# Performance work log

Hardware: AMD Instinct MI355X
Metric: run time of the kernel (lower is better)

Reference implementation:

```python
import math
import jax, jax.numpy as jnp
from jax import lax

D_MODEL = 1024
BATCH = 2
SEQ = 16384
DEPTH = 2
DEC_BATCH = 16
DEC_SEQ = 2048

HEAD_DIM = 64
N_EVEN = (DEPTH + 1) // 2
N_ODD = DEPTH // 2
DA_HEADS = 4
DA_VDIM = 2 * HEAD_DIM
DA_QK = DA_HEADS * 2 * HEAD_DIM
DA_V = DA_HEADS * DA_VDIM
HY_CH = D_MODEL // 2
HY_ORDER = 2
HY_BANDS = 8
HY_EMB = 1 + 2 * HY_BANDS
HY_HIDDEN = 64
HY_FAST_DECAY = 0.3
HY_SLOW_DECAY = 1.5
HY_TARGET = 1e-2
EVEN_IN = 2 * DA_QK + DA_V + 3 * HY_CH
EVEN_OUT = DA_V + HY_CH
NA_HEADS = 8
GRID_W = 64
NA_ROWS_MAX = 8
NA_COLS = 16
NA_W = NA_HEADS * HEAD_DIM
WG_HEADS = 8
WG_KV_HEADS = 2
WG_WINDOW = 128
WG_BLOCK = 128
WG_Q = WG_HEADS * HEAD_DIM
WG_KV = WG_KV_HEADS * HEAD_DIM
ODD_IN = 3 * NA_W + WG_Q + 2 * WG_KV
ODD_OUT = NA_W + WG_Q
T5_BUCKETS = 32
T5_MAX_DIST = 128
T5_HEADS = 8
N_MEM = 256
MEM_HEADS = 4
MEM_W = MEM_HEADS * HEAD_DIM
D_FF = 4 * D_MODEL
Q_BLOCK = 128
EPS = 1e-6
NEG_INF = -1e30


def rms_f32(x, g):
    xf = x.astype(jnp.float32)
    return xf * lax.rsqrt(jnp.mean(xf * xf, axis=-1, keepdims=True) + EPS) * g.astype(jnp.float32)


def rmsnorm(x, g):
    return rms_f32(x, g).astype(x.dtype)


def t5_bucket(rel):
    half = T5_BUCKETS // 2
    exact = half // 2
    n = jnp.abs(rel)
    nf = jnp.maximum(n, 1).astype(jnp.float32)
    large = exact + (jnp.log(nf / exact) / math.log(T5_MAX_DIST / exact) * (half - exact)).astype(jnp.int32)
    large = jnp.minimum(large, half - 1)
    return jnp.where(rel > 0, half, 0) + jnp.where(n < exact, n, large)


def lambda_init(layer):
    return 0.8 - 0.6 * math.exp(-0.3 * layer)


def diff_attention(q, k, v, lam, q_gain, k_gain, sub_gain, t5_table, lam_init):
    B, L = q.shape[:2]
    nb = L // Q_BLOCK
    q = rms_f32(q, q_gain) * (HEAD_DIM ** -0.5)
    k = rms_f32(k, k_gain)
    v = v.astype(jnp.float32)
    lf = lam.astype(jnp.float32)
    lam_val = jnp.exp(jnp.sum(lf[0] * lf[1])) - jnp.exp(jnp.sum(lf[2] * lf[3])) + lam_init
    qb = jnp.moveaxis(q.reshape(B, nb, Q_BLOCK, DA_HEADS, 2, HEAD_DIM), 1, 0)
    kpos = jnp.arange(L, dtype=jnp.int32)
    table = t5_table.astype(jnp.float32)

    def block(args):
        i, qi = args
        qpos = i * Q_BLOCK + jnp.arange(Q_BLOCK, dtype=jnp.int32)
        bias = table[t5_bucket(kpos[None, :] - qpos[:, None])]
        bias = jnp.transpose(bias, (2, 0, 1)).reshape(DA_HEADS, 2, Q_BLOCK, L)
        s = jnp.einsum('bqhmd,bkhmd->bhmqk', qi, k) + bias[None]
        p = jax.nn.softmax(s, axis=-1)
        a = p[:, :, 0] - lam_val * p[:, :, 1]
        return jnp.einsum('bhqk,bkhd->bqhd', a, v)

    o = lax.map(block, (jnp.arange(nb, dtype=jnp.int32), qb))
    o = jnp.moveaxis(o, 0, 1).reshape(B, L, DA_HEADS, DA_VDIM)
    o = rms_f32(o, sub_gain) * (1.0 - lam_init)
    return o.reshape(B, L, DA_V)


def hyena_filters(L, w1, b1, freq, w2, b2, w3):
    t_idx = jnp.arange(L, dtype=jnp.float32)
    t01 = t_idx / max(L - 1, 1)
    w = 2.0 * math.pi * t_idx / L
    f = jnp.linspace(1e-4, HY_BANDS - 1, HY_BANDS, dtype=jnp.float32)
    ang = w[:, None] * f[None, :]
    z = jnp.concatenate([t01[:, None], jnp.cos(ang), -jnp.sin(ang)], axis=-1)
    fr = freq.astype(jnp.float32)
    h = jnp.sin(fr[0] * (z @ w1.astype(jnp.float32) + b1.astype(jnp.float32)))
    h = jnp.sin(fr[1] * (h @ w2.astype(jnp.float32) + b2.astype(jnp.float32)))
    h = (h @ w3.astype(jnp.float32)).reshape(L, HY_ORDER, 2, HY_CH)
    min_decay = math.log(HY_TARGET) / HY_SLOW_DECAY
    max_decay = math.log(HY_TARGET) / HY_FAST_DECAY
    deltas = jnp.abs(jnp.linspace(min_decay, max_decay, HY_CH, dtype=jnp.float32))
    h = h * jnp.exp(-t01[:, None] * deltas[None, :])[:, None, None, :]
    fwd, bwd = h[:, :, 0], h[:, :, 1]
    k2 = jnp.concatenate([fwd, jnp.zeros((1, HY_ORDER, HY_CH), jnp.float32), bwd[1:][::-1]], axis=0)
    k2 = k2 / jnp.sum(jnp.abs(k2), axis=0, keepdims=True)
    return jnp.fft.rfft(k2, n=2 * L, axis=0)


def hyena_mixer(u, conv_w, conv_b, skip, kf):
    L = u.shape[1]
    up = jnp.pad(u, ((0, 0), (1, 1), (0, 0)))
    uc = up[:, :-2] * conv_w[0] + up[:, 1:-1] * conv_w[1] + up[:, 2:] * conv_w[2] + conv_b
    v, x1, x2 = jnp.split(uc.astype(jnp.float32), 3, axis=-1)
    sk = skip.astype(jnp.float32)
    z = v
    for o, gate in enumerate((x1, x2)):
        zc = jnp.fft.irfft(jnp.fft.rfft(z, n=2 * L, axis=1) * kf[:, o][None], n=2 * L, axis=1)[:, :L]
        z = gate * (zc + sk[o] * z)
    return z


def neighbourhood_attention(q, k, v, q_gain, k_gain, rpb):
    B, L = q.shape[:2]
    rows = L // GRID_W
    kr = min(NA_ROWS_MAX, rows)
    q = rms_f32(q, q_gain) * (HEAD_DIM ** -0.5)
    k = rms_f32(k, k_gain).reshape(B, rows, GRID_W, NA_HEADS, HEAD_DIM)
    v = v.astype(jnp.float32).reshape(B, rows, GRID_W, NA_HEADS, HEAD_DIM)
    qr = jnp.moveaxis(q.reshape(B, rows, GRID_W, NA_HEADS, HEAD_DIM), 1, 0)
    cols = jnp.arange(GRID_W, dtype=jnp.int32)
    c_start = jnp.clip(cols - NA_COLS // 2, 0, GRID_W - NA_COLS)
    idx_c = c_start[:, None] + jnp.arange(NA_COLS, dtype=jnp.int32)[None, :]
    dc = idx_c - cols[:, None] + (NA_COLS - 1)
    rpb_f = rpb.astype(jnp.float32)

    def row(args):
        r, qi = args
        r_start = jnp.clip(r - kr // 2, 0, rows - kr)
        kg = lax.dynamic_slice_in_dim(k, r_start, kr, axis=1)[:, :, idx_c]
        vg = lax.dynamic_slice_in_dim(v, r_start, kr, axis=1)[:, :, idx_c]
        dr = r_start + jnp.arange(kr, dtype=jnp.int32) - r + (NA_ROWS_MAX - 1)
        bias = rpb_f[:, dr[None, :, None], dc[:, None, :]]
        s = jnp.einsum('bchd,bicjhd->bhcij', qi, kg) + bias[None]
        p = jax.nn.softmax(s.reshape(B, NA_HEADS, GRID_W, kr * NA_COLS), axis=-1).reshape(s.shape)
        return jnp.einsum('bhcij,bicjhd->bchd', p, vg)

    o = lax.map(row, (jnp.arange(rows, dtype=jnp.int32), qr))
    return jnp.moveaxis(o, 0, 1).reshape(B, L, NA_W)


def window_gqa(q, k, v, q_gain, k_gain, sink, t5_table):
    B, L = q.shape[:2]
    nb = L // WG_BLOCK
    grp = WG_HEADS // WG_KV_HEADS
    q = (rms_f32(q, q_gain) * (HEAD_DIM ** -0.5)).reshape(B, nb, WG_BLOCK, WG_KV_HEADS, grp, HEAD_DIM)
    k = rms_f32(k, k_gain)
    v = v.astype(jnp.float32)

    def band(t):
        tp = jnp.pad(t, ((0, 0), (WG_BLOCK, WG_BLOCK), (0, 0), (0, 0)))
        tp = tp.reshape(B, nb + 2, WG_BLOCK, WG_KV_HEADS, HEAD_DIM)
        return jnp.concatenate([tp[:, :-2], tp[:, 1:-1], tp[:, 2:]], axis=2)

    kb, vb = band(k), band(v)
    qi = jnp.arange(WG_BLOCK, dtype=jnp.int32)
    ki = jnp.arange(3 * WG_BLOCK, dtype=jnp.int32)
    rel = ki[None, :] - WG_BLOCK - qi[:, None]
    bias = t5_table.astype(jnp.float32)[t5_bucket(rel)]
    bias = jnp.transpose(bias, (2, 0, 1)).reshape(WG_KV_HEADS, grp, WG_BLOCK, 3 * WG_BLOCK)
    kpos = jnp.arange(nb, dtype=jnp.int32)[:, None] * WG_BLOCK - WG_BLOCK + ki[None, :]
    valid = (jnp.abs(rel) <= WG_WINDOW)[None] & ((kpos >= 0) & (kpos < L))[:, None, :]
    s = jnp.einsum('bnqgrd,bnkgd->bngrqk', q, kb) + bias[None, None]
    s = jnp.where(valid[None, :, None, None], s, NEG_INF)
    sink_l = jnp.broadcast_to(sink.astype(jnp.float32).reshape(WG_KV_HEADS, grp, 1, 1), s.shape[:-1] + (1,))
    p = jax.nn.softmax(jnp.concatenate([s, sink_l], axis=-1), axis=-1)[..., :-1]
    o = jnp.einsum('bngrqk,bnkgd->bnqgrd', p, vb)
    return o.reshape(B, L, WG_Q)


def memory_attention(x, mem, norm_g, mem_norm_g, wq, wkv, wo, qg, kg):
    B, L, _ = x.shape
    M = mem.shape[1]
    h = rmsnorm(x, norm_g)
    m = rmsnorm(mem, mem_norm_g)
    q = rms_f32((h @ wq).reshape(B, L, MEM_HEADS, HEAD_DIM), qg) * (HEAD_DIM ** -0.5)
    kv = (m @ wkv).reshape(B, M, 2, MEM_HEADS, HEAD_DIM)
    k = rms_f32(kv[:, :, 0], kg)
    v = kv[:, :, 1].astype(jnp.float32)
    p = jax.nn.softmax(jnp.einsum('blhd,bmhd->bhlm', q, k), axis=-1)
    o = jnp.einsum('bhlm,bmhd->blhd', p, v).reshape(B, L, MEM_W)
    return o.astype(x.dtype) @ wo


def sq_relu_mlp(x, g, w1, w2):
    h = rmsnorm(x, g) @ w1
    return jnp.square(jax.nn.relu(h)) @ w2


def trunk(x, mem, t5_table, norm_mix, norm_mem, norm_memkv, norm_mlp,
          w_in_even, da_q_gain, da_k_gain, da_lambda, da_sub_gain,
          hy_conv_w, hy_conv_b, hy_w1, hy_b1, hy_freq, hy_w2, hy_b2, hy_w3, hy_skip, w_out_even,
          w_in_odd, na_q_gain, na_k_gain, na_rpb, wg_q_gain, wg_k_gain, wg_sink, w_out_odd,
          mem_wq, mem_wkv, mem_wo, mem_q_gain, mem_k_gain, mlp_w1, mlp_w2):
    B, L, _ = x.shape
    for layer in range(DEPTH):
        h = rmsnorm(x, norm_mix[layer])
        if layer % 2 == 0:
            j = layer // 2
            proj = h @ w_in_even[j]
            qa, ka, va, ub = jnp.split(proj, [DA_QK, 2 * DA_QK, 2 * DA_QK + DA_V], axis=-1)
            oa = diff_attention(qa.reshape(B, L, DA_HEADS, 2, HEAD_DIM),
                                ka.reshape(B, L, DA_HEADS, 2, HEAD_DIM),
                                va.reshape(B, L, DA_HEADS, DA_VDIM),
                                da_lambda[j], da_q_gain[j], da_k_gain[j], da_sub_gain[j],
                                t5_table, lambda_init(layer))
            kf = hyena_filters(L, hy_w1[j], hy_b1[j], hy_freq[j], hy_w2[j], hy_b2[j], hy_w3[j])
            ob = hyena_mixer(ub, hy_conv_w[j], hy_conv_b[j], hy_skip[j], kf)
            mix = jnp.concatenate([oa, ob], axis=-1).astype(x.dtype) @ w_out_even[j]
        else:
            j = layer // 2
            proj = h @ w_in_odd[j]
            qc, kc, vc, qd, kd, vd = jnp.split(
                proj, [NA_W, 2 * NA_W, 3 * NA_W, 3 * NA_W + WG_Q, 3 * NA_W + WG_Q + WG_KV], axis=-1)
            oc = neighbourhood_attention(qc.reshape(B, L, NA_HEADS, HEAD_DIM),
# ... rest of the reference not shown
```

## Files before the change

kernel.hip:

```cpp
#include <hip/hip_runtime.h>
#include <hip/hip_cooperative_groups.h>
#include <cstdio>
namespace cg = cooperative_groups;

#define DI __device__ __forceinline__
#define PROBE 0
typedef unsigned short bf16_t;
using bf16x8 = __attribute__((ext_vector_type(8))) short;
using s16x4 = __attribute__((ext_vector_type(4))) short;
using f32x4 = __attribute__((ext_vector_type(4))) float;
#define MFMA16(a, b, c) __builtin_amdgcn_mfma_f32_16x16x32_bf16((a), (b), (c), 0, 0, 0)

constexpr int NTHR = 512;
constexpr int T_ALL = 65536;
constexpr int T_P = 32768;
constexpr int LP = 16384, LS = 2048;
constexpr int DM = 1024;
constexpr float EPS = 1e-6f;
constexpr float LOG2E = 1.4426950408889634f;
constexpr float QSCALE = 0.125f * 1.4426950408889634f;
constexpr int SMEM_BYTES = 144 * 1024;
constexpr size_t MiB = (size_t)1 << 20;

constexpr size_t WS_XB = 0;
// ... 146 lines not shown
#pragma unroll
      for (int r = 0; r < 4; ++r) {
        float ss = 0.f;
#pragma unroll
        for (int n = 0; n < 4; ++n) ss += acc[m][n][r] * acc[m][n][r];
        ss = row16_sum(ss);
        const float sc = rsqrtf(ss * (1.0f / 64.0f) + EPS);
        bf16_t* d = sg.dst + (size_t)(rbase + 16 * m + r) * sg.ld + sg.col + l16;
#pragma unroll
        for (int n = 0; n < 4; ++n) d[16 * n] = f2bf(acc[m][n][r] * sc * gn[n]);
      }
      __builtin_amdgcn_sched_barrier(0);
    }
  } else if (sg.type == SEG_CHM || sg.type == SEG_CHMEM) {
#pragma unroll
    for (int m = 0; m < 8; ++m) {
#pragma unroll
      for (int n = 0; n < 4; ++n) {
        const int row = rbase + 16 * m; const int ch = sg.col + l16 + 16 * n;
        size_t off;
        if (sg.type == SEG_CHM) off = chm_index(sg.CH, row, ch);
        else off = ((size_t)((row >> 8) * 256 + ch) << 8) + (row & 255);
        uint2 v; v.x = pack2(acc[m][n][0], acc[m][n][1]); v.y = pack2(acc[m][n][2], acc[m][n][3]);
        *(uint2*)(sg.dst + off) = v;
      }
      __builtin_amdgcn_sched_barrier(0);
    }
  } else {
    float* Cs = (float*)shm;
    const int rr = tid >> 5, c4 = (tid & 31) * 4;
#pragma unroll 1
    for (int half = 0; half < 2; ++half) {
      if ((wc >> 1) == half) {
#pragma unroll
        for (int m = 0; m < 8; ++m)
#pragma unroll
          for (int n = 0; n < 4; ++n)
#pragma unroll
            for (int r = 0; r < 4; ++r) Cs[(128 * wr + 16 * m + 4 * g + r) * 132 + 64 * (wc & 1) + 16 * n + l16] = acc[m][n][r];
      }
      __syncthreads();
      const int cg = sg.col + 128 * half + c4;
      if (sg.type == SEG_MLP1) {
#pragma unroll 4
        for (int it = 0; it < 16; ++it) {
          const int lr = it * 16 + rr; const int row = m0 + lr;
          f32x4 v = *(const f32x4*)(Cs + lr * 132 + c4);
          v[0] = fmaxf(v[0], 0.f); v[1] = fmaxf(v[1], 0.f); v[2] = fmaxf(v[2], 0.f); v[3] = fmaxf(v[3], 0.f);
          uint2 u; u.x = pack2(v[0] * v[0], v[1] * v[1]); u.y = pack2(v[2] * v[2], v[3] * v[3]);
          *(uint2*)(sg.dst + (size_t)row * sg.ld + cg) = u;
        }
      } else {
#pragma unroll 1
        for (int it0 = 0; it0 < 16; it0 += 8) {
          f32x4 xv[8];
#pragma unroll
          for (int k = 0; k < 8; ++k) {
            const int row = m0 + (it0 + k) * 16 + rr;
            const float* xo;
            if (sg.xin0) xo = (row < T_P) ? sg.xin0 + (size_t)row * DM : sg.xin1 + (size_t)(row - T_P) * DM;
            else xo = sg.xout + (size_t)row * DM;
            xv[k] = *(const f32x4*)(xo + cg);
          }
#pragma unroll
          for (int k = 0; k < 8; ++k) {
            const int lr = (it0 + k) * 16 + rr; const int row = m0 + lr;
            f32x4 v = *(const f32x4*)(Cs + lr * 132 + c4);
            v += xv[k];
            *(f32x4*)(sg.xout + (size_t)row * DM + cg) = v;
            if (sg.xb) { uint2 u; u.x = pack2(v[0], v[1]); u.y = pack2(v[2], v[3]); *(uint2*)(sg.xb + (size_t)row * DM + cg) = u; }
            if (sg.rs_out) {
              float ss = v[0] * v[0] + v[1] * v[1] + v[2] * v[2] + v[3] * v[3];
              ss = row16_sum(ss); ss += __shfl_xor(ss, 16);
              if ((tid & 31) == 0) atomicAdd(sg.rs_out + row, ss);
            }
          }
        }
      }
      __syncthreads();
    }
  }
}

enum { AM_MEM = 0, AM_DIFF = 1, AM_WG = 2, AM_NA = 3 };
constexpr int ATT_LUT_OFS = 73728;
constexpr int ATT_O0_OFS = 77824;

template <int VD, int MODE>
DI void attn_core(char* smem, const bf16_t* Q, int ldq, const bf16_t* K, int ldk, const bf16_t* Vt, int ldv,
                  int qpos0, int kbeg, int kend, int nrows, float sink_l2, float (&O)[2][VD / 16][4]) {
  constexpr int NDB = VD / 16;
  constexpr int STAGE = 8192 + VD * 128;
  constexpr int NL = 1 + VD / 64;
  extern __shared__ __attribute__((aligned(16))) char shm[];
  const int tid = opaque((int)threadIdx.x), lane = tid & 63, wave = tid >> 6;
  const int l16 = lane & 15, g = lane >> 4;
  const float* lut = (const float*)(smem + ATT_LUT_OFS);
  bf16x8 qf[2][2];
#pragma unroll
  for (int qb = 0; qb < 2; ++qb)
#pragma unroll
    for (int kk = 0; kk < 2; ++kk) qf[qb][kk] = *(const bf16x8*)(Q + (size_t)(32 * wave + 16 * qb + l16) * ldq + 32 * kk + 8 * g);
  float m[2] = {-1e30f, -1e30f}, l[2] = {0.f, 0.f};
#pragma unroll
  for (int qb = 0; qb < 2; ++qb)
#pragma unroll
    for (int db = 0; db < NDB; ++db)
#pragma unroll
      for (int r = 0; r < 4; ++r) O[qb][db][r] = 0.f;
  const int wq0 = qpos0 + 32 * wave;
  const int srow = 8 * wave + (lane >> 3);
  const int schunk = (lane & 7) ^ (lane >> 3);
#define ATT_ISSUE(k0_, st_) do { \
    __builtin_amdgcn_global_load_lds((const unsigned*)(K + (size_t)((k0_) + srow) * ldk + 8 * schunk), (__attribute__((address_space(3))) unsigned*)(shm + (st_) * STAGE + wave * 1024), 16, 0, 0); \
    __builtin_amdgcn_global_load_lds((const unsigned*)(Vt + (size_t)(srow) * ldv + (k0_) + 8 * schunk), (__attribute__((address_space(3))) unsigned*)(shm + (st_) * STAGE + 8192 + wave * 1024), 16, 0, 0); \
    if (VD == 128) __builtin_amdgcn_global_load_lds((const unsigned*)(Vt + (size_t)(srow + 64) * ldv + (k0_) + 8 * schunk), (__attribute__((address_space(3))) unsigned*)(shm + (st_) * STAGE + 8192 + 8192 + wave * 1024), 16, 0, 0); } while (0)
  const int ntile = (kend - kbeg) >> 6;
  ATT_ISSUE(kbeg, 0);
  if (ntile > 1) { ATT_ISSUE(kbeg + 64, 1); asm volatile("s_waitcnt vmcnt(%0)" :: "n"(NL) : "memory"); }
  else asm volatile("s_waitcnt vmcnt(0)" ::: "memory");
  __builtin_amdgcn_s_barrier();
  int it = 0, st = 0;
  for (int k0 = kbeg; k0 < kend; k0 += 64, ++it) {
    { const int st2 = (st >= 1) ? st - 1 : 2; if (it + 2 < ntile) ATT_ISSUE(k0 + 128, st2); }
    const char* Ks = shm + st * STAGE; const char* Vs = Ks + 8192;
    bool active = true;
    if (MODE == AM_WG) active = !(k0 + 63 < wq0 - 128 || k0 > wq0 + 31 + 128);
    int na_rs = 0; const int qr = wq0 >> 6, kr = k0 >> 6;
    if (MODE == AM_NA) { na_rs = min(max(qr - 4, 0), nrows - 8); active = (kr >= na_rs && kr < na_rs + 8); }
    if (active) {
      f32x4 S[2][4];
#pragma unroll
      for (int kb = 0; kb < 4; ++kb) {
        bf16x8 kf0 = *(const bf16x8*)(Ks + (16 * kb + l16) * 128 + ((g ^ (l16 & 7)) << 4));
        bf16x8 kf1 = *(const bf16x8*)(Ks + (16 * kb + l16) * 128 + (((4 + g) ^ (l16 & 7)) << 4));
#pragma unroll
        for (int qb = 0; qb < 2; ++qb) {
          f32x4 z = (f32x4){0.f, 0.f, 0.f, 0.f};
          z = MFMA16(kf0, qf[qb][0], z);
          S[qb][kb] = MFMA16(kf1, qf[qb][1], z);
        }
      }
      float coff = 0.f;
      bool lut_tile = false;
      if (MODE == AM_DIFF) {
        if (k0 + 63 - wq0 <= -128) coff = lut[0];
        else if (k0 - (wq0 + 31) >= 128) coff = lut[256];
        else lut_tile = true;
      }
#pragma unroll
      for (int qb = 0; qb < 2; ++qb) {
        const int q = wq0 + 16 * qb + l16;
        if ((MODE == AM_DIFF && lut_tile) || MODE == AM_WG) {
#pragma unroll
          for (int kb = 0; kb < 4; ++kb)
#pragma unroll
            for (int r = 0; r < 4; ++r) {
              const int rel = k0 + 16 * kb + 4 * g + r - q;
              const int rc = min(max(rel, -128), 128);
              float s = S[qb][kb][r] + lut[rc + 128];
              if (MODE == AM_WG && (rel > 128 || rel < -128)) s = -1e30f;
              S[qb][kb][r] = s;
            }
        } else if (MODE == AM_NA) {
          const int qc = q & 63;
          const int cs = min(max(qc - 8, 0), 48);
// ... 564 lines not shown
  const float tl = (float)t / (float)L;
  float a = t01 * w1[j] + b1[j];
#pragma unroll
  for (int k = 0; k < 8; ++k) {
    const float fk = 1e-4f + (float)k * ((7.0f - 1e-4f) / 7.0f);
    const float rev = tl * fk;
    a += cos_rev(rev) * w1[(1 + k) * 64 + j] - sin_rev(rev) * w1[(9 + k) * 64 + j];
  }
  const float h1 = sin_rev(fr[j] * a * 0.15915494309189535f);
  float a2 = b2[j];
  for (int i = 0; i < 64; ++i) a2 += __shfl(h1, i) * w2[i * 64 + j];
  dst[(size_t)j * L + t] = f2bf(sin_rev(fr[64 + j] * a2 * 0.15915494309189535f));
}

constexpr int PREP_NW = 768 + 256 + 576 + 256 + 64 + 64 + 128 + 128 + 64 + 64 + 1024 + 1024 + 1024 + 1024;
constexpr int PREP_T_ROWS = PREP_NW;
constexpr int PREP_T_MEM = PREP_T_ROWS + 8192;
constexpr int PREP_T_H2 = PREP_T_MEM + 576;
constexpr int PREP_T_MISC = PREP_T_H2 + 2304;
constexpr int PREP_TOTAL = PREP_T_MISC + 1;

DI void phase_prep(char* smem, const Params& p) {
  const int tid = threadIdx.x, wave = tid >> 6;
#pragma unroll 1
  for (int task = blockIdx.x; task < PREP_TOTAL; task += gridDim.x) {
    if (task < PREP_NW) {
      int t = task, id = 0;
      for (; id < 14; ++id) { WMat m = get_wmat(p, id); int n = (m.K >> 6) * (m.N >> 6); if (t < n) break; t -= n; }
      WMat m = get_wmat(p, id);
      prep_wtile(smem, m, t);
    } else if (task < PREP_T_MEM) {
      const int row = (task - PREP_T_ROWS) * 8 + wave;
      const float* src = (row < T_P) ? p.in[0] + (size_t)row * DM : p.in[1] + (size_t)(row - T_P) * DM;
      float* RS = (float*)(p.ws + WS_MISC + MS_RS);
      prep_row(src, (bf16_t*)(p.ws + WS_XB) + (size_t)row * DM, RS + row);
      if ((tid & 63) < 5) RS[(size_t)(1 + (tid & 63)) * T_ALL + row] = 0.f;
    } else if (task < PREP_T_H2) {
      const int row = (task - PREP_T_MEM) * 8 + wave;
      const float* src = (row < 512) ? p.in[2] + (size_t)row * DM : p.in[3] + (size_t)(row - 512) * DM;
      prep_row(src, (bf16_t*)(p.ws + WS_R1) + (size_t)row * DM, (float*)(p.ws + WS_MISC + MS_RSM) + row);
    } else if (task < PREP_T_MISC) {
      const int t = (task - PREP_T_H2) * 8 + wave;
      if (t < LP) prep_h2(p, LP, t, (bf16_t*)(p.ws + WS_MISC + MS_H2P));
      else prep_h2(p, LS, t - LP, (bf16_t*)(p.ws + WS_MISC + MS_H2S));
    } else {
      float* lut = (float*)(p.ws + WS_MISC + MS_LUT);
      for (int i = tid; i < 8 * 257; i += NTHR) {
        const int hh = i / 257, rel = (i % 257) - 128;
        const int n = rel < 0 ? -rel : rel;
        int bkt;
        if (n < 8) bkt = n; else { bkt = 2 + (31 - __clz(n * n)); if (bkt > 15) bkt = 15; }
        if (rel > 0) bkt += 16;
        lut[i] = p.in[4][bkt * 8 + hh] * LOG2E;
      }
      if (tid < 64) {
        const float* lf = p.in[12];
        float a = lf[tid] * lf[64 + tid], b = lf[128 + tid] * lf[192 + tid];
#pragma unroll
        for (int s = 32; s >= 1; s >>= 1) { a += __shfl_xor(a, s); b += __shfl_xor(b, s); }
        if (tid == 0) *(float*)(p.ws + WS_MISC + MS_LAM) = expf(a) - expf(b) + 0.2f;
      }
    }
  }
}

DI Seg seg_inproj(const Params& p, int layer, int col0, const float* rs) {
  Seg s{}; s.rs = rs; s.scale = 1.0f;
  if (layer == 0) {
    if (col0 < 512) { s.type = SEG_NORM; s.dst = (bf16_t*)(p.ws + WS_R0); s.ld = 512; s.col = col0; s.gain = p.in[10]; s.scale = QSCALE; }
    else if (col0 < 1024) { s.type = SEG_NORM; s.dst = (bf16_t*)((char*)p.out + 192 * MiB); s.ld = 512; s.col = col0 - 512; s.gain = p.in[11]; }
    else if (col0 < 1536) { s.type = SEG_CHM; s.dst = (bf16_t*)(p.ws + WS_R2); s.CH = 512; s.col = col0 - 1024; }
    else { s.type = SEG_CHM; s.dst = (bf16_t*)p.out; s.CH = 1536; s.col = col0 - 1536; }
  } else {
    if (col0 < 512) { s.type = SEG_NORM; s.dst = (bf16_t*)(p.ws + WS_R0); s.ld = 512; s.col = col0; s.gain = p.in[25]; s.scale = QSCALE; }
    else if (col0 < 1024) { s.type = SEG_NORM; s.dst = (bf16_t*)(p.ws + WS_R1); s.ld = 512; s.col = col0 - 512; s.gain = p.in[26]; }
    else if (col0 < 1536) { s.type = SEG_CHM; s.dst = (bf16_t*)(p.ws + WS_R2); s.CH = 512; s.col = col0 - 1024; }
    else if (col0 < 2048) { s.type = SEG_NORM; s.dst = (bf16_t*)(p.ws + WS_R3); s.ld = 512; s.col = col0 - 1536; s.gain = p.in[28]; s.scale = QSCALE; }
    else if (col0 < 2176) { s.type = SEG_NORM; s.dst = (bf16_t*)(p.ws + WS_KD); s.ld = 128; s.col = col0 - 2048; s.gain = p.in[29]; }
    else { s.type = SEG_CHM; s.dst = (bf16_t*)(p.ws + WS_VDT); s.CH = 128; s.col = col0 - 2176; }
  }
  return s;
}

DI void phase_inproj(char* smem, const Params& p, int layer) {
  const int NTn = layer == 0 ? 12 : 9;
  const int n_main = 256 * NTn;
  const int n_total = n_main + (layer == 0 ? 72 : 0);
  const bf16_t* W = (const bf16_t*)(p.ws + WS_W);
  const int wc = (threadIdx.x >> 6) & 3;
#pragma unroll 1
  for (int tile = blockIdx.x; tile < n_total; tile += gridDim.x) {
    if (tile < n_main) {
      const int mt = tile / NTn, nt = tile % NTn;
      GemmArgs ga{(const bf16_t*)(p.ws + WS_XB), nullptr, 1 << 30, DM, W + (layer == 0 ? W_INE : W_INO), DM, DM};
      Seg s = seg_inproj(p, layer, nt * 256 + 64 * wc, (const float*)(p.ws + WS_MISC + MS_RS) + (size_t)(layer * 3) * T_ALL);
      gemm_tile(smem, ga, mt * 256, nt * 256, s);
    } else {
      const int t2 = tile - n_main; const int l = t2 / 36, r = t2 % 36; const int mt = r >> 1, nt = r & 1;
      GemmArgs ga{(const bf16_t*)(p.ws + WS_R1), nullptr, 1 << 30, DM, W + W_KV + (size_t)l * 512 * 1024, DM, DM};
      Seg s{}; s.rs = (const float*)(p.ws + WS_MISC + MS_RSM); s.scale = 1.0f;
      const int col0 = nt * 256 + 64 * wc;
      if (col0 < 256) { s.type = SEG_NORM; s.dst = (bf16_t*)(p.ws + WS_MISC + MS_MK) + (size_t)l * 18 * 256 * 256; s.ld = 256; s.col = col0; s.gain = p.in[36] + l * 64; }
      else { s.type = SEG_CHMEM; s.dst = (bf16_t*)(p.ws + WS_MISC + MS_MVT) + (size_t)l * 18 * 256 * 256; s.col = col0 - 256; }
      gemm_tile(smem, ga, mt * 256, nt * 256, s);
    }
  }
}

DI void phase_mixer0(char* smem, const Params& p) {
#pragma unroll 1
  for (int item = blockIdx.x; item < 2048; item += gridDim.x) {
    const int kind = item >> 9, idx = item & 511;
#ifndef SUBP
#define SUBP -1
#endif
    if (kind == 0 || kind == 2) {
      if (PROBE & 4) diff_item(smem, p, (kind == 2 ? 512 : 0) + idx, true);
      diff_item(smem, p, (kind == 2 ? 512 : 0) + idx);
    } else if (kind == 1) {
      if (PROBE & 8) hyena_item<14, 1, 1>(smem, p, idx, 0);
      hyena_item<14, 1, 1>(smem, p, idx, 0);
    } else {
      if (PROBE & 8) hyena_item<11, 4, 2>(smem, p, idx, T_P);
      hyena_item<11, 4, 2>(smem, p, idx, T_P);
    }
  }
}
DI void phase_mixer1(char* smem, const Params& p) {
#pragma unroll 1
  for (int item = blockIdx.x; item < 4096; item += gridDim.x) {
    if (PROBE & 16) { if (item < 2048) na_item(smem, p, item, true); else wg_item(smem, p, item - 2048, true); }
    if (item < 2048) na_item(smem, p, item); else wg_item(smem, p, item - 2048);
  }
}

DI void phase_post(char* smem, const Params& p, int layer) {
  const bf16_t* W = (const bf16_t*)(p.ws + WS_W);
  float* RS = (float*)(p.ws + WS_MISC + MS_RS);
  bf16_t* XB = (bf16_t*)(p.ws + WS_XB);
  bf16_t* H = (bf16_t*)(p.ws + (layer == 0 ? WS_H_L0 : WS_H_L1));
  bf16_t* QM = (bf16_t*)(p.ws + WS_QM);
  const int wn = (threadIdx.x >> 6) & 1;
#pragma unroll 1
  for (int mt = blockIdx.x; mt < 256; mt += gridDim.x) {
    const int m0 = mt * 256;
    if (layer == 0) {
      const bf16_t* OBt = (const bf16_t*)(p.ws + WS_R3);
      bf16_t* OB = (bf16_t*)(p.ws + WS_R1);
      const int tid = threadIdx.x;
#pragma unroll 1
      for (int chunk = 0; chunk < 4; ++chunk) {
        __syncthreads();
        {
          const int c = tid >> 2, part = tid & 3;
          const uint4* src = (const uint4*)(OBt + chm_index(512, m0, chunk * 128 + c) + part * 64);
#pragma unroll
          for (int i = 0; i < 8; ++i) *(uint4*)(smem + c * 528 + part * 128 + i * 16) = src[i];
        }
        __syncthreads();
#pragma unroll 2
        for (int it = 0; it < 8; ++it) {
          const int item = it * NTHR + tid; const int t = item & 255, c8 = item >> 8;
          unsigned short v[8];
#pragma unroll
          for (int j = 0; j < 8; ++j) v[j] = *(const unsigned short*)(smem + (c8 * 8 + j) * 528 + t * 2);
          uint4 u; u.x = v[0] | ((unsigned)v[1] << 16); u.y = v[2] | ((unsigned)v[3] << 16); u.z = v[4] | ((unsigned)v[5] << 16); u.w = v[6] | ((unsigned)v[7] << 16);
          *(uint4*)(OB + (size_t)(m0 + t) * 512 + chunk * 128 + c8 * 8) = u;
        }
      }
      __syncthreads();
    }
#ifndef CHAINP
#define CHAINP -1
#endif
    if (CHAINP < 0 || CHAINP == 1) {
      GemmArgs ga{(const bf16_t*)(p.ws + WS_R0), (const bf16_t*)(p.ws + (layer == 0 ? WS_R1 : WS_R3)), 512, 512, W + (layer == 0 ? W_OUTE : W_OUTO), DM, DM};
      Seg s{}; s.type = SEG_RESID; s.xin0 = layer == 0 ? p.in[0] : nullptr; s.xin1 = layer == 0 ? p.in[1] : nullptr;
      s.xout = p.out; s.xb = XB; s.rs_out = RS + (size_t)(layer * 3 + 1) * T_ALL;
      _Pragma("unroll 1") for (int nt = 0; nt < 4; ++nt) { s.col = nt * 256; gemm_tile(smem, ga, m0, nt * 256, s); }
    }
    block_sync_global();
    if (CHAINP < 0 || CHAINP == 2) {
      GemmArgs ga{XB, nullptr, 1 << 30, DM, W + W_Q + (size_t)layer * 256 * 1024, DM, DM};
      Seg s{}; s.type = SEG_NORM; s.rs = RS + (size_t)(layer * 3 + 1) * T_ALL; s.dst = QM; s.ld = 256; s.gain = p.in[35] + layer * 64; s.scale = QSCALE;
      s.col = 64 * ((threadIdx.x >> 6) & 3);
      gemm_tile(smem, ga, m0, 0, s);
    }
    block_sync_global();
    if (CHAINP < 0 || CHAINP == 3) mem_attn_tile(smem, p, layer, m0);
    block_sync_global();
    if (CHAINP < 0 || CHAINP == 4) {
      GemmArgs ga{QM, nullptr, 1 << 30, 256, W + W_O + (size_t)layer * 1024 * 256, 256, 256};
      Seg s{}; s.type = SEG_RESID; s.xout = p.out; s.xb = XB; s.rs_out = RS + (size_t)(layer * 3 + 2) * T_ALL;
      _Pragma("unroll 1") for (int nt = 0; nt < 4; ++nt) { s.col = nt * 256; gemm_tile(smem, ga, m0, nt * 256, s); }
    }
    block_sync_global();
    if (CHAINP < 0 || CHAINP == 5) _Pragma("unroll 1") for (int hc = 0; hc < 4; ++hc) {
      {
        GemmArgs ga{XB, nullptr, 1 << 30, DM, W + W_1 + (size_t)layer * 4096 * 1024 + (size_t)hc * 1024 * 1024, DM, DM};
        Seg s{}; s.type = SEG_MLP1; s.rs = RS + (size_t)(layer * 3 + 2) * T_ALL; s.dst = H; s.ld = 1024;
        _Pragma("unroll 1") for (int nt = 0; nt < 4; ++nt) { s.col = nt * 256; gemm_tile(smem, ga, m0, nt * 256, s); }
      }
      block_sync_global();
      {
        GemmArgs ga{H, nullptr, 1 << 30, 1024, W + W_2 + (size_t)layer * 4096 * 1024 + (size_t)hc * 1024, 4096, 1024};
        Seg s{}; s.type = SEG_RESID; s.xout = p.out;
        if (hc == 3 && layer == 0) { s.xb = XB; s.rs_out = RS + (size_t)3 * T_ALL; }
        _Pragma("unroll 1") for (int nt = 0; nt < 4; ++nt) { s.col = nt * 256; gemm_tile(smem, ga, m0, nt * 256, s); }
      }
      block_sync_global();
    }
  }
  (void)wn;
}

__global__ void __launch_bounds__(NTHR) fwd_kernel(Params p, int ph_lo, int ph_hi) {
  extern __shared__ __attribute__((aligned(16))) char smem[];
#define RUN_PHASE(i_, call_) if (ph_lo <= (i_) && (i_) <= ph_hi) { if ((i_) > ph_lo) { __threadfence(); cg::this_grid().sync(); } call_; }
  RUN_PHASE(0, phase_prep(smem, p))
  if (PROBE & 1) { __syncthreads(); phase_prep(smem, p); }
  RUN_PHASE(1, phase_inproj(smem, p, 0))
  if (PROBE & 2) { __syncthreads(); phase_inproj(smem, p, 0); }
  RUN_PHASE(2, phase_mixer0(smem, p))
  RUN_PHASE(3, phase_post(smem, p, 0))
  RUN_PHASE(4, phase_inproj(smem, p, 1))
  if (PROBE & 2) { __syncthreads(); phase_inproj(smem, p, 1); }
  RUN_PHASE(5, phase_mixer1(smem, p))
  RUN_PHASE(6, phase_post(smem, p, 1))
}

#ifndef ONE_LAUNCH
#define ONE_LAUNCH 1
#endif

extern "C" void kernel_launch(void* const* d_in, const int* in_sizes, int n_in, void* d_out, int out_size, void* d_ws, size_t ws_size,
                              hipStream_t stream) {
  static int grid = 0;
  if (grid == 0) {
    if (n_in != 39 || ws_size < WS_NEED || out_size != T_ALL * DM) { fprintf(stderr, "kernel_launch: unexpected shapes n_in %d ws %zu out %d\n", n_in, ws_size, out_size); grid = -1; return; }
    if (hipFuncSetAttribute((const void*)fwd_kernel, hipFuncAttributeMaxDynamicSharedMemorySize, SMEM_BYTES) != hipSuccess) { fprintf(stderr, "hipFuncSetAttribute failed\n"); grid = -1; return; }
    int dev = 0, cus = 0, per_cu = 0;
    hipGetDevice(&dev);
    hipDeviceGetAttribute(&cus, hipDeviceAttributeMultiprocessorCount, dev);
    hipOccupancyMaxActiveBlocksPerMultiprocessor(&per_cu, (const void*)fwd_kernel, NTHR, SMEM_BYTES);
    if (per_cu < 1 || cus < 1) { fprintf(stderr, "occupancy query: %d blocks/CU, %d CUs\n", per_cu, cus); grid = -1; return; }
    grid = cus;
  }
  if (grid < 0) return;
  Params p{};
  for (int i = 0; i < 39; ++i) p.in[i] = (const float*)d_in[i];
  p.out = (float*)d_out; p.ws = (char*)d_ws;
#if ONE_LAUNCH
  int lo = 0, hi = 6;
  void* args[] = {&p, &lo, &hi};
  hipError_t e = hipLaunchCooperativeKernel((const void*)fwd_kernel, dim3(grid), dim3(NTHR), args, SMEM_BYTES, stream);
  if (e != hipSuccess) fprintf(stderr, "cooperative launch failed: %s\n", hipGetErrorString(e));
#else
  for (int ph = 0; ph <= 6; ++ph) hipLaunchKernelGGL(fwd_kernel, dim3(grid), dim3(NTHR), SMEM_BYTES, stream, p, ph, ph);
#endif
}
```

Baseline: 11.51 ms.

## Replace per-tile GEMM with persistent streaming GEMM with cross-tile prefetch

Introduces gemm_stream, a persistent 256x256 GEMM that stages A/B through LDS using global_load_lds direct loads with a double-buffered, interleaved MFMA/load schedule. It prefetches the next tile's first K-steps during the current tile's last iteration so the pipeline stays full across tiles. All projection, memory, MLP and residual GEMMs move onto it, with a transposed-operand variant for channel-major outputs and an XCD-aware tile schedule for the input projection. The epilogues are rewritten for the new fragment layout. This adds considerable complexity and barrier-heavy code, and it risks register pressure.

```diff
diff --git a/kernel.hip b/kernel.hip
--- a/kernel.hip
+++ b/kernel.hip
@@ -252,6 +252,253 @@
   }
 }
 
+#define LAS3 __attribute__((address_space(3)))
+constexpr int S8_HTB = 128 * 64 * 2;
+DI int s8_perm32(int rho) { const int n = rho >> 4, i = rho & 15; return 8 * (i >> 2) + 4 * n + (i & 3); }
+struct SUnit { int m0, n0; };
+
+template <bool NAT>
+DI void s8_mma(f32x4 (&acc)[4][2], const bf16x8 (&At)[4][2], const bf16x8 (&Bt)[2][2]) {
+  __builtin_amdgcn_s_setprio(1);
+#pragma unroll
+  for (int m = 0; m < 4; ++m)
+#pragma unroll
+    for (int n = 0; n < 2; ++n)
+#pragma unroll
+      for (int k = 0; k < 2; ++k) acc[m][n] = NAT ? MFMA16(At[m][k], Bt[n][k], acc[m][n]) : MFMA16(Bt[n][k], At[m][k], acc[m][n]);
+  __builtin_amdgcn_s_setprio(0);
+}
+
+template <bool NAT>
+DI void s8_epilogue(const f32x4 (&acc)[2][2][4][2], const Seg& sg, int m0, int wr, int fr, int fq) {
+  if (!NAT && sg.type == SEG_NORM) {
+    float gn[2][8];
+#pragma unroll
+    for (int bj = 0; bj < 2; ++bj)
+#pragma unroll
+      for (int k = 0; k < 8; ++k) gn[bj][k] = sg.gain[32 * bj + 8 * fq + k] * sg.scale;
+#pragma unroll
+    for (int ai = 0; ai < 2; ++ai)
+#pragma unroll
+      for (int m = 0; m < 4; ++m) {
+        const int row = m0 + 128 * ai + 64 * wr + 16 * m + fr;
+        float ss = 0.f;
+#pragma unroll
+        for (int bj = 0; bj < 2; ++bj)
+#pragma unroll
+          for (int n = 0; n < 2; ++n)
+#pragma unroll
+            for (int j = 0; j < 4; ++j) ss += acc[ai][bj][m][n][j] * acc[ai][bj][m][n][j];
+        ss += __shfl_xor(ss, 16); ss += __shfl_xor(ss, 32);
+        const float sc = rsqrtf(ss * (1.0f / 64.0f) + EPS);
+#pragma unroll
+        for (int bj = 0; bj < 2; ++bj) {
+          uint4 u;
+          u.x = pack2(acc[ai][bj][m][0][0] * sc * gn[bj][0], acc[ai][bj][m][0][1] * sc * gn[bj][1]);
+          u.y = pack2(acc[ai][bj][m][0][2] * sc * gn[bj][2], acc[ai][bj][m][0][3] * sc * gn[bj][3]);
+          u.z = pack2(acc[ai][bj][m][1][0] * sc * gn[bj][4], acc[ai][bj][m][1][1] * sc * gn[bj][5]);
+          u.w = pack2(acc[ai][bj][m][1][2] * sc * gn[bj][6], acc[ai][bj][m][1][3] * sc * gn[bj][7]);
+          *(uint4*)(sg.dst + (size_t)row * sg.ld + sg.col + 32 * bj + 8 * fq) = u;
+        }
+        __builtin_amdgcn_sched_barrier(0);
+      }
+  } else if (NAT) {
+#pragma unroll
+    for (int ai = 0; ai < 2; ++ai)
+#pragma unroll
+      for (int m = 0; m < 4; ++m) {
+        const int row = m0 + 128 * ai + 64 * wr + 16 * m + 4 * fq;
+        const f32x4 rv = *(const f32x4*)(sg.rs + row);
+        f32x4 sc;
+#pragma unroll
+        for (int j = 0; j < 4; ++j) sc[j] = rsqrtf(rv[j] * (1.0f / 1024.0f) + EPS);
+#pragma unroll
+        for (int bj = 0; bj < 2; ++bj)
+#pragma unroll
+          for (int n = 0; n < 2; ++n) {
+            const int ch = sg.col + 32 * bj + 8 * (fr >> 2) + 4 * n + (fr & 3);
+            size_t off;
+            if (sg.type == SEG_CHM) off = chm_index(sg.CH, row, ch);
+            else off = ((size_t)((row >> 8) * 256 + ch) << 8) + (row & 255);
+            const f32x4 v = acc[ai][bj][m][n] * sc;
+            uint2 u; u.x = pack2(v[0], v[1]); u.y = pack2(v[2], v[3]);
+            *(uint2*)(sg.dst + off) = u;
+          }
+        __builtin_amdgcn_sched_barrier(0);
+      }
+  } else if (sg.type == SEG_CHM) {
+#pragma unroll
+    for (int ai = 0; ai < 2; ++ai)
+#pragma unroll
+      for (int m = 0; m < 4; ++m) {
+        const int row = m0 + 128 * ai + 64 * wr + 16 * m + fr;
+        const float sc = rsqrtf(sg.rs[row] * (1.0f / 1024.0f) + EPS);
+#pragma unroll
+        for (int bj = 0; bj < 2; ++bj)
+#pragma unroll
+          for (int n = 0; n < 2; ++n)
+#pragma unroll
+            for (int j = 0; j < 4; ++j) sg.dst[chm_index(sg.CH, row, sg.col + 32 * bj + 8 * fq + 4 * n + j)] = f2bf(acc[ai][bj][m][n][j] * sc);
+        __builtin_amdgcn_sched_barrier(0);
+      }
+  } else if (sg.type == SEG_MLP1) {
+#pragma unroll
+    for (int ai = 0; ai < 2; ++ai) {
+      float sc[4];
+#pragma unroll
+      for (int m = 0; m < 4; ++m) sc[m] = rsqrtf(sg.rs[m0 + 128 * ai + 64 * wr + 16 * m + fr] * (1.0f / 1024.0f) + EPS);
+#pragma unroll
+      for (int m = 0; m < 4; ++m) {
+        const int row = m0 + 128 * ai + 64 * wr + 16 * m + fr;
+#pragma unroll
+        for (int bj = 0; bj < 2; ++bj) {
+          f32x4 a = acc[ai][bj][m][0] * sc[m], b = acc[ai][bj][m][1] * sc[m];
+#pragma unroll
+          for (int j = 0; j < 4; ++j) { a[j] = fmaxf(a[j], 0.f); a[j] *= a[j]; b[j] = fmaxf(b[j], 0.f); b[j] *= b[j]; }
+          uint4 u; u.x = pack2(a[0], a[1]); u.y = pack2(a[2], a[3]); u.z = pack2(b[0], b[1]); u.w = pack2(b[2], b[3]);
+          *(uint4*)(sg.dst + (size_t)row * sg.ld + sg.col + 32 * bj + 8 * fq) = u;
+        }
+        __builtin_amdgcn_sched_barrier(0);
+      }
+    }
+  } else {
+#pragma unroll
+    for (int ai = 0; ai < 2; ++ai)
+#pragma unroll
+      for (int mp = 0; mp < 2; ++mp) {
+        f32x4 xv[2][2][2];
+#pragma unroll
+        for (int mm = 0; mm < 2; ++mm) {
+          const int row = m0 + 128 * ai + 64 * wr + 16 * (2 * mp + mm) + fr;
+          const float* xo;
+          if (sg.xin0) xo = (row < T_P) ? sg.xin0 + (size_t)row * DM : sg.xin1 + (size_t)(row - T_P) * DM;
+          else xo = sg.xout + (size_t)row * DM;
+#pragma unroll
+          for (int bj = 0; bj < 2; ++bj) { xv[mm][bj][0] = *(const f32x4*)(xo + sg.col + 32 * bj + 8 * fq); xv[mm][bj][1] = *(const f32x4*)(xo + sg.col + 32 * bj + 8 * fq + 4); }
+        }
+#pragma unroll
+        for (int mm = 0; mm < 2; ++mm) {
+          const int m = 2 * mp + mm;
+          const int row = m0 + 128 * ai + 64 * wr + 16 * m + fr;
+          float ss = 0.f;
+#pragma unroll
+          for (int bj = 0; bj < 2; ++bj) {
+            const f32x4 a = acc[ai][bj][m][0] + xv[mm][bj][0], b = acc[ai][bj][m][1] + xv[mm][bj][1];
+            float* op = sg.xout + (size_t)row * DM + sg.col + 32 * bj + 8 * fq;
+            *(f32x4*)op = a; *(f32x4*)(op + 4) = b;
+            if (sg.xb) { uint4 u; u.x = pack2(a[0], a[1]); u.y = pack2(a[2], a[3]); u.z = pack2(b[0], b[1]); u.w = pack2(b[2], b[3]); *(uint4*)(sg.xb + (size_t)row * DM + sg.col + 32 * bj + 8 * fq) = u; }
+#pragma unroll
+            for (int j = 0; j < 4; ++j) ss += a[j] * a[j] + b[j] * b[j];
+          }
+          if (sg.rs_out) {
+            ss += __shfl_xor(ss, 16); ss += __shfl_xor(ss, 32);
+            if (fq == 0) atomicAdd(sg.rs_out + row, ss);
+          }
+          __builtin_amdgcn_sched_barrier(0);
+        }
+        __builtin_amdgcn_sched_barrier(0);
+      }
+  }
+}
+
+template <bool NAT, class Sched, class SegFn>
+DI void gemm_stream(const GemmArgs& ga, const Sched& S, const SegFn& segfn) {
+  extern __shared__ __attribute__((aligned(16))) char shm[];
+  LAS3 unsigned char* lds = (LAS3 unsigned char*)shm;
+  const int tid = opaque((int)threadIdx.x), wid = __builtin_amdgcn_readfirstlane(tid >> 6), lane = tid & 63, wr = wid >> 2, wc = wid & 3, fr = lane & 15, fq = lane >> 4;
+  const int nt = ga.K >> 6, kst = ga.ksplit >> 6;
+  unsigned voffA[2], voffB[2];
+#pragma unroll
+  for (int i = 0; i < 2; ++i) {
+    int R, C; g_stage_rc(tid * 16 + i * 8192, R, C);
+    const int Rb = ((R & ~31) << 1) + s8_perm32(R & 31);
+    voffA[i] = (unsigned)(R * ga.lda + C) * 2u; voffB[i] = (unsigned)(Rb * ga.ldw + C) * 2u;
+  }
+  const size_t hstepA = (size_t)128 * ga.lda * 2, hstepB = (size_t)32 * ga.ldw * 2;
+  const unsigned ldsw = (unsigned)wid * 1024u;
+  const int aoff = g_lds_byte(wr * 64 + fr, fq * 8), boff = g_lds_byte(wc * 32 + fr, fq * 8);
+#define S8_SA(b, h) (((b) * 2 + (h)) * S8_HTB)
+#define S8_SB(b, h) ((4 + (b) * 2 + (h)) * S8_HTB)
+#define S8_STAGE(bufoff, gbase, voff) do { _Pragma("unroll") for (int _i = 0; _i < 2; ++_i) \
+    __builtin_amdgcn_global_load_lds((const unsigned*)((const char*)(gbase) + (voff)[_i]), (LAS3 unsigned*)(lds + (bufoff) + ldsw + _i * 8192), 16, 0, 0); } while (0)
+#define S8_LDA(dst, b, h) do { _Pragma("unroll") for (int m = 0; m < 4; ++m) _Pragma("unroll") for (int k = 0; k < 2; ++k) dst[m][k] = *(const LAS3 bf16x8*)(lds + S8_SA(b, h) + aoff + m * 2048 + k * 1024); } while (0)
+#define S8_LDB(dst, b, h) do { _Pragma("unroll") for (int n = 0; n < 2; ++n) _Pragma("unroll") for (int k = 0; k < 2; ++k) dst[n][k] = *(const LAS3 bf16x8*)(lds + S8_SB(b, h) + boff + n * 2048 + k * 1024); } while (0)
+#define S8_MMA(ai, bj, At, Bt) s8_mma<NAT>(acc[ai][bj], At, Bt)
+#define S8_WAIT_V(n) asm volatile("s_waitcnt vmcnt(" #n ")" ::: "memory")
+#define S8_WAIT_L(n) asm volatile("s_waitcnt lgkmcnt(" #n ")" ::: "memory")
+#define S8_BAR __builtin_amdgcn_s_barrier()
+#define S8_SCHED __builtin_amdgcn_sched_barrier(0)
+  auto aptr = [&](const SUnit& u, int t) -> const char* {
+    return (const char*)((t < kst ? ga.A0 + (size_t)t * 64 : ga.A1 + (size_t)(t - kst) * 64) + (size_t)u.m0 * ga.lda);
+  };
+  auto bptr = [&](const SUnit& u, int t) -> const char* { return (const char*)(ga.Wt + (size_t)u.n0 * ga.ldw + (size_t)t * 64); };
+  SUnit cur, nxt; int ui = 0;
+  if (!S.next(0, cur)) return;
+  f32x4 acc[2][2][4][2];
+#pragma unroll
+  for (int a = 0; a < 2; ++a)
+#pragma unroll
+    for (int b = 0; b < 2; ++b)
+#pragma unroll
+      for (int m = 0; m < 4; ++m)
+#pragma unroll
+        for (int n = 0; n < 2; ++n) acc[a][b][m][n] = (f32x4){0.f, 0.f, 0.f, 0.f};
+  bf16x8 At[4][2], B0[2][2], B1[2][2];
+  Seg seg = segfn(cur, wc);
+  { const char* cA = aptr(cur, 0); const char* cB = bptr(cur, 0); const char* cA1 = aptr(cur, 1); const char* cB1 = bptr(cur, 1);
+    S8_STAGE(S8_SB(0, 0), cB, voffB); S8_STAGE(S8_SA(0, 0), cA, voffA); S8_STAGE(S8_SB(0, 1), cB + hstepB, voffB); S8_STAGE(S8_SA(0, 1), cA + hstepA, voffA);
+    if (wr == 1) S8_BAR;
+    S8_WAIT_V(4); S8_BAR;
+    S8_STAGE(S8_SB(1, 0), cB1, voffB); S8_STAGE(S8_SA(1, 0), cA1, voffA); S8_STAGE(S8_SB(1, 1), cB1 + hstepB, voffB);
+    S8_WAIT_V(6); S8_BAR; }
+  for (;;) {
+    const bool has_next = S.next(ui + 1, nxt);
+    const SUnit nu = has_next ? nxt : cur;
+#pragma unroll 1
+    for (int t = 0; t < nt; t += 2) {
+      const bool last = (t == nt - 2);
+      const char* a1 = aptr(cur, t + 1);
+      const char* a2 = last ? aptr(nu, 0) : aptr(cur, t + 2); const char* b2 = last ? bptr(nu, 0) : bptr(cur, t + 2);
+      const char* a3 = last ? aptr(nu, 1) : aptr(cur, t + 3); const char* b3 = last ? bptr(nu, 1) : bptr(cur, t + 3);
+      S8_LDB(B0, 0, 0); S8_SCHED; S8_LDA(At, 0, 0); S8_STAGE(S8_SA(1, 1), a1 + hstepA, voffA);
+      S8_WAIT_L(8); S8_BAR; S8_WAIT_L(0); S8_MMA(0, 0, At, B0); S8_BAR; S8_SCHED;
+      S8_LDB(B1, 0, 1); S8_STAGE(S8_SB(0, 0), b2, voffB);
+      S8_BAR; S8_WAIT_L(0); S8_MMA(0, 1, At, B1); S8_BAR;
+      S8_LDA(At, 0, 1); S8_STAGE(S8_SA(0, 0), a2, voffA);
+      S8_BAR; S8_WAIT_L(0); S8_MMA(1, 0, At, B0); S8_BAR; S8_SCHED;
+      S8_STAGE(S8_SB(0, 1), b2 + hstepB, voffB);
+      S8_WAIT_V(6); S8_BAR; S8_MMA(1, 1, At, B1); S8_BAR;
+      S8_LDB(B0, 1, 0); S8_SCHED; S8_LDA(At, 1, 0); S8_STAGE(S8_SA(0, 1), a2 + hstepA, voffA);
+      S8_WAIT_L(8); S8_BAR; S8_WAIT_L(0); S8_MMA(0, 0, At, B0); S8_BAR; S8_SCHED;
+      S8_LDB(B1, 1, 1); S8_STAGE(S8_SB(1, 0), b3, voffB);
+      S8_BAR; S8_WAIT_L(0); S8_MMA(0, 1, At, B1); S8_BAR;
+      S8_LDA(At, 1, 1); S8_STAGE(S8_SA(1, 0), a3, voffA);
+      S8_BAR; S8_WAIT_L(0); S8_MMA(1, 0, At, B0); S8_BAR; S8_SCHED;
+      S8_STAGE(S8_SB(1, 1), b3 + hstepB, voffB);
+      S8_WAIT_V(6); S8_BAR; S8_MMA(1, 1, At, B1); S8_BAR;
+    }
+#ifndef S8_NOEPI
+    { const int lane2 = opaque((int)__builtin_amdgcn_mbcnt_hi(~0u, __builtin_amdgcn_mbcnt_lo(~0u, 0u))); s8_epilogue<NAT>(acc, seg, cur.m0, wr, lane2 & 15, lane2 >> 4); }
+#else
+    if (seg.type == 77) *(f32x4*)(seg.xout + fr) = acc[0][0][0][0] + acc[1][1][3][1] + acc[0][1][2][0] + acc[1][0][1][1];
+#endif
+    if (!has_next) break;
+#pragma unroll
+    for (int a = 0; a < 2; ++a)
+#pragma unroll
+      for (int b = 0; b < 2; ++b)
+#pragma unroll
+        for (int m = 0; m < 4; ++m)
+#pragma unroll
+          for (int n = 0; n < 2; ++n) acc[a][b][m][n] = (f32x4){0.f, 0.f, 0.f, 0.f};
+    cur = nxt; ++ui;
+    seg = segfn(cur, wc);
+  }
+  S8_WAIT_V(0);
+  if (wr == 0) S8_BAR;
+  S8_BAR;
+}
+
 enum { AM_MEM = 0, AM_DIFF = 1, AM_WG = 2, AM_NA = 3 };
 constexpr int ATT_LUT_OFS = 73728;
 constexpr int ATT_O0_OFS = 77824;
@@ -982,29 +1229,43 @@
   return s;
 }
 
+struct SchedInproj { int xcd, jx, per, rows_per, nt_lo, nt_n;
+  DI bool next(int i, SUnit& u) const { const int q = jx + i * per; if (q >= rows_per * nt_n) return false; u.m0 = (xcd * rows_per + q / nt_n) * 256; u.n0 = (nt_lo + q % nt_n) * 256; return true; } };
+struct SchedOne { int m0, n0; bool valid;
+  DI bool next(int i, SUnit& u) const { if (i > 0 || !valid) return false; u.m0 = m0; u.n0 = n0; return true; } };
+struct SchedRow { int m0, n;
+  DI bool next(int i, SUnit& u) const { if (i >= n) return false; u.m0 = m0; u.n0 = i * 256; return true; } };
+
 DI void phase_inproj(char* smem, const Params& p, int layer) {
-  const int NTn = layer == 0 ? 12 : 9;
-  const int n_main = 256 * NTn;
-  const int n_total = n_main + (layer == 0 ? 72 : 0);
   const bf16_t* W = (const bf16_t*)(p.ws + WS_W);
-  const int wc = (threadIdx.x >> 6) & 3;
-#pragma unroll 1
-  for (int tile = blockIdx.x; tile < n_total; tile += gridDim.x) {
-    if (tile < n_main) {
-      const int mt = tile / NTn, nt = tile % NTn;
-      GemmArgs ga{(const bf16_t*)(p.ws + WS_XB), nullptr, 1 << 30, DM, W + (layer == 0 ? W_INE : W_INO), DM, DM};
-      Seg s = seg_inproj(p, layer, nt * 256 + 64 * wc, (const float*)(p.ws + WS_MISC + MS_RS) + (size_t)(layer * 3) * T_ALL);
-      gemm_tile(smem, ga, mt * 256, nt * 256, s);
+  const int nxg = (gridDim.x >= 8 && (gridDim.x & 7) == 0) ? 8 : 1;
+  {
+    GemmArgs ga{(const bf16_t*)(p.ws + WS_XB), nullptr, 1 << 30, DM, W + (layer == 0 ? W_INE : W_INO), DM, DM};
+    const int xc = blockIdx.x % nxg, jx = blockIdx.x / nxg, per = gridDim.x / nxg, rp = 256 / nxg;
+    const float* rs = (const float*)(p.ws + WS_MISC + MS_RS) + (size_t)(layer * 3) * T_ALL;
+    auto sf = [&](const SUnit& u, int wc) -> Seg { return seg_inproj(p, layer, u.n0 + 64 * wc, rs); };
+    if (layer == 0) {
+      gemm_stream<false>(ga, SchedInproj{xc, jx, per, rp, 0, 4}, sf);
+      gemm_stream<true>(ga, SchedInproj{xc, jx, per, rp, 4, 8}, sf);
     } else {
-      const int t2 = tile - n_main; const int l = t2 / 36, r = t2 % 36; const int mt = r >> 1, nt = r & 1;
-      GemmArgs ga{(const bf16_t*)(p.ws + WS_R1), nullptr, 1 << 30, DM, W + W_KV + (size_t)l * 512 * 1024, DM, DM};
+      gemm_stream<false>(ga, SchedInproj{xc, jx, per, rp, 0, 4}, sf);
+      gemm_stream<true>(ga, SchedInproj{xc, jx, per, rp, 4, 2}, sf);
+      gemm_stream<false>(ga, SchedInproj{xc, jx, per, rp, 6, 3}, sf);
+    }
+  }
+  if (layer == 0) {
+    const int t2 = blockIdx.x; const int l = t2 / 36, r = t2 % 36;
+    GemmArgs ga{(const bf16_t*)(p.ws + WS_R1), nullptr, 1 << 30, DM, W + W_KV + (size_t)(l & 1) * 512 * 1024, DM, DM};
+    auto sfm = [&](const SUnit& u, int wc) -> Seg {
       Seg s{}; s.rs = (const float*)(p.ws + WS_MISC + MS_RSM); s.scale = 1.0f;
-      const int col0 = nt * 256 + 64 * wc;
+      const int col0 = u.n0 + 64 * wc;
       if (col0 < 256) { s.type = SEG_NORM; s.dst = (bf16_t*)(p.ws + WS_MISC + MS_MK) + (size_t)l * 18 * 256 * 256; s.ld = 256; s.col = col0; s.gain = p.in[36] + l * 64; }
       else { s.type = SEG_CHMEM; s.dst = (bf16_t*)(p.ws + WS_MISC + MS_MVT) + (size_t)l * 18 * 256 * 256; s.col = col0 - 256; }
-      gemm_tile(smem, ga, mt * 256, nt * 256, s);
-    }
-  }
+      return s; };
+    gemm_stream<false>(ga, SchedOne{(r >> 1) * 256, 0, t2 < 72 && (r & 1) == 0}, sfm);
+    gemm_stream<true>(ga, SchedOne{(r >> 1) * 256, 256, t2 < 72 && (r & 1) == 1}, sfm);
+  }
+  (void)smem;
 }
 
 DI void phase_mixer0(char* smem, const Params& p) {
@@ -1077,14 +1338,13 @@
       GemmArgs ga{(const bf16_t*)(p.ws + WS_R0), (const bf16_t*)(p.ws + (layer == 0 ? WS_R1 : WS_R3)), 512, 512, W + (layer == 0 ? W_OUTE : W_OUTO), DM, DM};
       Seg s{}; s.type = SEG_RESID; s.xin0 = layer == 0 ? p.in[0] : nullptr; s.xin1 = layer == 0 ? p.in[1] : nullptr;
       s.xout = p.out; s.xb = XB; s.rs_out = RS + (size_t)(layer * 3 + 1) * T_ALL;
-      _Pragma("unroll 1") for (int nt = 0; nt < 4; ++nt) { s.col = nt * 256; gemm_tile(smem, ga, m0, nt * 256, s); }
+      gemm_stream<false>(ga, SchedRow{m0, 4}, [&](const SUnit& u, int wc) -> Seg { Seg t = s; t.col = u.n0 + 64 * wc; return t; });
     }
     block_sync_global();
     if (CHAINP < 0 || CHAINP == 2) {
       GemmArgs ga{XB, nullptr, 1 << 30, DM, W + W_Q + (size_t)layer * 256 * 1024, DM, DM};
       Seg s{}; s.type = SEG_NORM; s.rs = RS + (size_t)(layer * 3 + 1) * T_ALL; s.dst = QM; s.ld = 256; s.gain = p.in[35] + layer * 64; s.scale = QSCALE;
-      s.col = 64 * ((threadIdx.x >> 6) & 3);
-      gemm_tile(smem, ga, m0, 0, s);
+      gemm_stream<false>(ga, SchedRow{m0, 1}, [&](const SUnit& u, int wc) -> Seg { Seg t = s; t.col = u.n0 + 64 * wc; return t; });
     }
     block_sync_global();
     if (CHAINP < 0 || CHAINP == 3) mem_attn_tile(smem, p, layer, m0);
@@ -1092,21 +1352,21 @@
     if (CHAINP < 0 || CHAINP == 4) {
       GemmArgs ga{QM, nullptr, 1 << 30, 256, W + W_O + (size_t)layer * 1024 * 256, 256, 256};
       Seg s{}; s.type = SEG_RESID; s.xout = p.out; s.xb = XB; s.rs_out = RS + (size_t)(layer * 3 + 2) * T_ALL;
-      _Pragma("unroll 1") for (int nt = 0; nt < 4; ++nt) { s.col = nt * 256; gemm_tile(smem, ga, m0, nt * 256, s); }
+      gemm_stream<false>(ga, SchedRow{m0, 4}, [&](const SUnit& u, int wc) -> Seg { Seg t = s; t.col = u.n0 + 64 * wc; return t; });
     }
     block_sync_global();
     if (CHAINP < 0 || CHAINP == 5) _Pragma("unroll 1") for (int hc = 0; hc < 4; ++hc) {
       {
         GemmArgs ga{XB, nullptr, 1 << 30, DM, W + W_1 + (size_t)layer * 4096 * 1024 + (size_t)hc * 1024 * 1024, DM, DM};
         Seg s{}; s.type = SEG_MLP1; s.rs = RS + (size_t)(layer * 3 + 2) * T_ALL; s.dst = H; s.ld = 1024;
-        _Pragma("unroll 1") for (int nt = 0; nt < 4; ++nt) { s.col = nt * 256; gemm_tile(smem, ga, m0, nt * 256, s); }
+        gemm_stream<false>(ga, SchedRow{m0, 4}, [&](const SUnit& u, int wc) -> Seg { Seg t = s; t.col = u.n0 + 64 * wc; return t; });
       }
       block_sync_global();
       {
         GemmArgs ga{H, nullptr, 1 << 30, 1024, W + W_2 + (size_t)layer * 4096 * 1024 + (size_t)hc * 1024, 4096, 1024};
         Seg s{}; s.type = SEG_RESID; s.xout = p.out;
         if (hc == 3 && layer == 0) { s.xb = XB; s.rs_out = RS + (size_t)3 * T_ALL; }
-        _Pragma("unroll 1") for (int nt = 0; nt < 4; ++nt) { s.col = nt * 256; gemm_tile(smem, ga, m0, nt * 256, s); }
+        gemm_stream<false>(ga, SchedRow{m0, 4}, [&](const SUnit& u, int wc) -> Seg { Seg t = s; t.col = u.n0 + 64 * wc; return t; });
       }
       block_sync_global();
     }
```

Result: faster. 10.69 ms (-7.1%).
